# Kernel tuning notes

Measured on AMD Instinct MI355X. Metric: run time of the kernel, lower is better.

## Reference

```python
"""Hybrid streaming-encoder residual block (Hymba-style parallel head groups).

Each layer has two sub-layers, each RMS-normalised and adaLN-modulated by a per-sequence
conditioning vector c.
  1. Mixer: one combined input projection feeds two parallel head groups.
     - Forgetting attention (FoX): 8 heads x 128. Softmax logits get a cumulative log-forget-gate
       bias, with a per-frame causal mask.
     - S5 diagonal complex SSM: 64 channel groups x 16 channels. Each group drives one 64-dim
       complex state (ZOH, associative scan). Output Re(C x) + D u, then a GLU.
     Each group's output is RMS-normalised, the two are concatenated, passed through one output
     projection, and added to the residual through an adaLN gate.
  2. Channel mixer: gated MLP with a causal depthwise conv (width 3) on the gate branch before
     SiLU, added to the residual through an adaLN gate.
A final RMSNorm is applied at the end.

Inputs:  x (BATCH, SEQ, D_MODEL) float32, c (BATCH, D_MODEL) float32, plus per-layer parameters
         stacked along a leading DEPTH axis.
Output:  (BATCH, SEQ, D_MODEL).
"""
import math
import jax, jax.numpy as jnp
from jax import lax

D_MODEL = 2048
BATCH = 1
SEQ = 8192
DEPTH = 1

MIX_WIDTH = D_MODEL
ATTN_WIDTH = MIX_WIDTH // 2
HEAD_DIM = 128
N_ATTN_HEADS = ATTN_WIDTH // HEAD_DIM
SSM_WIDTH = MIX_WIDTH - ATTN_WIDTH
SSM_GROUP = 16
N_SSM_GROUPS = SSM_WIDTH // SSM_GROUP
SSM_STATE = 64
IN_WIDTH = 3 * ATTN_WIDTH + N_ATTN_HEADS + SSM_WIDTH
D_FF = 256 * ((8 * D_MODEL // 3 + 255) // 256)
CONV_WIDTH = 3
Q_BLOCK = 128
N_MOD = 6
EPS = 1e-6
DT_MIN = 1e-3
DT_MAX = 1e-1


def rms_norm(x, g):
    xf = x.astype(jnp.float32)
    y = xf * lax.rsqrt(jnp.mean(xf * xf, axis=-1, keepdims=True) + EPS)
    return (y * g.astype(jnp.float32)).astype(x.dtype)


def modulate(h, shift, scale):
    return h * (1 + scale[:, None, :]) + shift[:, None, :]


def forgetting_attention(q, k, v, f_logit):
    """FoX attention.
    q, k, v: (B,S,H,Dh); f_logit: (B,S,H).
    logit[t,s] = q_t.k_s / sqrt(Dh) + sum_{s<j<=t} log sigmoid(f_logit_j), restricted to s <= t.
    The sweep runs over 128-query blocks, each against its causal key prefix.
    """
    B, S, H, Dh = q.shape
    log_f = jax.nn.log_sigmoid(f_logit.astype(jnp.float32))
    cum = jnp.transpose(jnp.cumsum(log_f, axis=1), (0, 2, 1))
    scale = Dh ** -0.5
    outs = []
    for blk in range(S // Q_BLOCK):
        q0 = blk * Q_BLOCK
        q1 = q0 + Q_BLOCK
        qb = q[:, q0:q1]
        kb = k[:, :q1]
        vb = v[:, :q1]
        s = jnp.einsum('bqhd,bkhd->bhqk', qb, kb, preferred_element_type=jnp.float32) * scale
        s = s + (cum[:, :, q0:q1, None] - cum[:, :, None, :q1])
        t_idx = q0 + jnp.arange(Q_BLOCK)
        s_idx = jnp.arange(q1)
        causal = s_idx[None, :] <= t_idx[:, None]
        s = jnp.where(causal, s, -jnp.inf)
        p = jax.nn.softmax(s, axis=-1)
        outs.append(jnp.einsum('bhqk,bkhd->bqhd', p.astype(vb.dtype), vb))
    return jnp.concatenate(outs, axis=1)


def s5_ssm(u, a_re, a_im, log_dt, b_re, b_im, c_re, c_im, d_skip):
    """S5 complex-diagonal SSM, MIMO within each channel group.
    u: (B,S,G*16); a_re, a_im: (G,P); log_dt: (G,); b_*: (G,P,16); c_*: (G,16,P); d_skip: (G,16).
    Discretisation (ZOH): Abar = exp(dt A), Bbar = (Abar - 1) / A * B.
    Recurrence: x_t = Abar x_{t-1} + Bbar u_t.  Output: y_t = Re(C x_t) + D u_t.
    """
    B, S, _ = u.shape
    uf = u.astype(jnp.float32).reshape(B, S, N_SSM_GROUPS, SSM_GROUP)
    a_re = a_re.astype(jnp.float32)
    a_im = a_im.astype(jnp.float32)
    dt = jnp.exp(log_dt.astype(jnp.float32))[:, None]
    mag = jnp.exp(dt * a_re)
    ab_re = mag * jnp.cos(dt * a_im)
    ab_im = mag * jnp.sin(dt * a_im)
    n_re = ab_re - 1
    n_im = ab_im
    den = a_re * a_re + a_im * a_im
    z_re = (n_re * a_re + n_im * a_im) / den
    z_im = (n_im * a_re - n_re * a_im) / den
    bu_re = jnp.einsum('bsgh,gph->bsgp', uf, b_re.astype(jnp.float32))
    bu_im = jnp.einsum('bsgh,gph->bsgp', uf, b_im.astype(jnp.float32))
    e_re = z_re * bu_re - z_im * bu_im
    e_im = z_re * bu_im + z_im * bu_re
    a_re_t = jnp.broadcast_to(ab_re, e_re.shape)
    a_im_t = jnp.broadcast_to(ab_im, e_im.shape)

    def combine(left, right):
        a1r, a1i, b1r, b1i = left
        a2r, a2i, b2r, b2i = right
        return (a2r * a1r - a2i * a1i,
                a2r * a1i + a2i * a1r,
                a2r * b1r - a2i * b1i + b2r,
                a2r * b1i + a2i * b1r + b2i)

    _, _, x_re, x_im = lax.associative_scan(combine, (a_re_t, a_im_t, e_re, e_im), axis=1)
    y = (jnp.einsum('bsgp,ghp->bsgh', x_re, c_re.astype(jnp.float32))
         - jnp.einsum('bsgp,ghp->bsgh', x_im, c_im.astype(jnp.float32))
         + d_skip.astype(jnp.float32) * uf)
    return y.reshape(B, S, SSM_WIDTH).astype(u.dtype)


def causal_dwconv(a, w, bias):
    S = a.shape[1]
    ap = jnp.pad(a, ((0, 0), (CONV_WIDTH - 1, 0), (0, 0)))
    out = bias
    for i in range(CONV_WIDTH):
        out = out + w[i] * ap[:, i:i + S]
    return out


def setup_inputs(seed: int = 0) -> dict:
    key = jax.random.key(seed)
    ks = jax.random.split(key, 32)
    L, D = DEPTH, D_MODEL
    G, P, Hc = N_SSM_GROUPS, SSM_STATE, SSM_GROUP
    nrm = lambda k, shape, s: jax.random.normal(k, shape, jnp.float32) * s
    gain = lambda k, shape: 1.0 + 0.02 * jax.random.normal(k, shape, jnp.float32)
    n_idx = jnp.arange(P, dtype=jnp.float32)
    return {
        "x": nrm(ks[0], (BATCH, SEQ, D), 1.0),
        "c": nrm(ks[1], (BATCH, D), 1.0),
        "w_ada": nrm(ks[2], (L, D, N_MOD * D), 0.5 * D ** -0.5),
        "b_ada": nrm(ks[3], (L, N_MOD * D), 0.02),
        "g_mix": gain(ks[4], (L, D)),
        "w_in": nrm(ks[5], (L, D, IN_WIDTH), D ** -0.5),
        "b_f": 2.0 + 0.5 * jax.random.normal(ks[6], (L, N_ATTN_HEADS), jnp.float32),
        "a_re": -0.5 + nrm(ks[7], (L, G, P), 0.01),
        "a_im": math.pi * n_idx + nrm(ks[8], (L, G, P), 0.01),
        "log_dt": jax.random.uniform(ks[9], (L, G), jnp.float32, math.log(DT_MIN), math.log(DT_MAX)),
        "ssm_b_re": nrm(ks[10], (L, G, P, Hc), (2 * Hc) ** -0.5),
        "ssm_b_im": nrm(ks[11], (L, G, P, Hc), (2 * Hc) ** -0.5),
        "ssm_c_re": nrm(ks[12], (L, G, Hc, P), (2 * P) ** -0.5 * 4.0),
        "ssm_c_im": nrm(ks[13], (L, G, Hc, P), (2 * P) ** -0.5 * 4.0),
        "ssm_d": nrm(ks[14], (L, G, Hc), 0.5),
        "w_glu": nrm(ks[15], (L, SSM_WIDTH, SSM_WIDTH), SSM_WIDTH ** -0.5),
        "b_glu": nrm(ks[16], (L, SSM_WIDTH), 0.02),
        "g_attn_out": gain(ks[17], (L, ATTN_WIDTH)),
        "g_ssm_out": gain(ks[18], (L, SSM_WIDTH)),
        "w_out": nrm(ks[19], (L, MIX_WIDTH, D), MIX_WIDTH ** -0.5),
        "g_ffn": gain(ks[20], (L, D)),
        "w_up": nrm(ks[21], (L, D, 2 * D_FF), D ** -0.5),
        "conv_w": nrm(ks[22], (L, CONV_WIDTH, D_FF), CONV_WIDTH ** -0.5),
        "conv_b": nrm(ks[23], (L, D_FF), 0.02),
        "w_down": nrm(ks[24], (L, D_FF, D), D_FF ** -0.5),
        "g_final": gain(ks[25], (D,)),
    }


def reference(x, c, w_ada, b_ada, g_mix, w_in, b_f, a_re, a_im, log_dt, ssm_b_re, ssm_b_im,
              ssm_c_re, ssm_c_im, ssm_d, w_glu, b_glu, g_attn_out, g_ssm_out, w_out, g_ffn,
              w_up, conv_w, conv_b, w_down, g_final):
    B, S, D = x.shape
    h = x
    cond = jax.nn.silu(c)
    splits = [ATTN_WIDTH, 2 * ATTN_WIDTH, 3 * ATTN_WIDTH, 3 * ATTN_WIDTH + N_ATTN_HEADS]
    for l in range(DEPTH):
        mod = cond @ w_ada[l] + b_ada[l]
        sh1, sc1, gt1, sh2, sc2, gt2 = jnp.split(mod, N_MOD, axis=-1)

        hn = modulate(rms_norm(h, g_mix[l]), sh1, sc1)
        proj = hn @ w_in[l]
        q, k, v, f_logit, u = jnp.split(proj, splits, axis=-1)
        q = q.reshape(B, S, N_ATTN_HEADS, HEAD_DIM)
        k = k.reshape(B, S, N_ATTN_HEADS, HEAD_DIM)
        v = v.reshape(B, S, N_ATTN_HEADS, HEAD_DIM)
        attn = forgetting_attention(q, k, v, f_logit + b_f[l]).reshape(B, S, ATTN_WIDTH)

        y = s5_ssm(u, a_re[l], a_im[l], log_dt[l], ssm_b_re[l], ssm_b_im[l],
                   ssm_c_re[l], ssm_c_im[l], ssm_d[l])
        y = jax.nn.gelu(y)
        y = y * jax.nn.sigmoid(y @ w_glu[l] + b_glu[l])

        mixed = jnp.concatenate([rms_norm(attn, g_attn_out[l]), rms_norm(y, g_ssm_out[l])], axis=-1)
        h = h + gt1[:, None, :] * (mixed @ w_out[l])

        hn = modulate(rms_norm(h, g_ffn[l]), sh2, sc2)
        up = hn @ w_up[l]
        a_br, b_br = jnp.split(up, 2, axis=-1)
        a_br = causal_dwconv(a_br, conv_w[l], conv_b[l])
        h = h + gt2[:, None, :] * ((jax.nn.silu(a_br) * b_br) @ w_down[l])
    return rms_norm(h, g_final)
```

## Files before the change

### kernel.hip

```cpp
#include <hip/hip_runtime.h>
#include <hip/hip_cooperative_groups.h>
#include <cstdio>
#include <cstdint>
namespace cg = cooperative_groups;

constexpr int SEQ = 8192, DM = 2048, AW = 1024, HD = 128, NH = 8, SW = 1024, NG = 64, GCH = 16, NP = 64, INW = 4104, DFF = 5632;
constexpr int CL = 32, NCH = SEQ / CL;
constexpr int KA = CL * GCH + 2 * NP;
constexpr float EPS = 1e-6f;
constexpr size_t MiB = 1u << 20, KiB = 1024;
constexpr size_t WS_CTL = 0, CTL_ZERO_BYTES = 1 * MiB;
constexpr size_t WS_NRM = 512 * KiB;
constexpr size_t WS_MODP = 1 * MiB;
constexpr size_t WS_MOD = 2 * MiB;
constexpr size_t WS_LF = 2 * MiB + 64 * KiB;
constexpr size_t WS_CBR = 2 * MiB + 320 * KiB;
constexpr size_t WS_P32 = 2 * MiB + 576 * KiB;
constexpr size_t WS_SSQ = 3 * MiB;
constexpr size_t WS_SSQ2 = 4 * MiB;
constexpr size_t WS_WDT = 8 * MiB;
constexpr size_t WS_W1T = 30 * MiB;
constexpr size_t WS_WGT = 46 * MiB;
constexpr size_t WS_WOT = 48 * MiB;
constexpr size_t WS_WUT = 56 * MiB;
constexpr size_t WS_GC = 100 * MiB;
constexpr size_t WS_WEND = 140 * MiB;
constexpr size_t WS_AALL = 156 * MiB;
constexpr size_t WS_QKV = 176 * MiB;
constexpr size_t WS_YB = 224 * MiB;
constexpr size_t WS_MIX = 240 * MiB;
constexpr size_t WS_HN = 280 * MiB;
constexpr size_t WS_ABUF = 100 * MiB;
constexpr size_t WS_BBUF = 188 * MiB;
constexpr size_t WS_END = 312 * MiB;
static_assert(WS_ABUF + (size_t)SEQ * DFF * 2 <= WS_BBUF && WS_BBUF + (size_t)SEQ * DFF * 2 <= WS_HN && WS_HN + (size_t)SEQ * DM * 2 <= WS_END, "ws map");
static_assert(WS_WUT + (size_t)2 * DFF * DM * 2 <= WS_GC && WS_GC + (size_t)NG * 512 * KA * 2 <= WS_WEND && WS_WEND + (size_t)NG * 256 * 512 * 2 <= WS_AALL && WS_AALL + (size_t)NG * 256 * KA * 2 <= WS_QKV, "ws map 2");
static_assert(WS_QKV + (size_t)3 * SEQ * AW * 2 <= WS_YB && WS_YB + (size_t)SEQ * SW * 2 <= WS_MIX && WS_MIX + (size_t)SEQ * DM * 2 <= WS_HN, "ws map 3");
static_assert(WS_WDT + (size_t)DM * DFF * 2 <= WS_W1T && WS_W1T + (size_t)4096 * DM * 2 <= WS_WGT && WS_WOT + (size_t)DM * DM * 2 <= WS_WUT, "ws map 4");
constexpr int LDS_BYTES = 147456;
constexpr int RING_BYTES = 131072;

typedef float f32x4_t __attribute__((ext_vector_type(4)));
typedef unsigned u32x4_t __attribute__((ext_vector_type(4)));
typedef unsigned u32x2_t __attribute__((ext_vector_type(2)));
__device__ __forceinline__ float bf_lo(unsigned w) { return __uint_as_float(w << 16); }
__device__ __forceinline__ float bf_hi(unsigned w) { return __uint_as_float(w & 0xffff0000u); }
__device__ __forceinline__ float fast_sigmoid(float z) { return __builtin_amdgcn_rcpf(1.0f + __builtin_amdgcn_exp2f(-1.4426950408889634f * z)); }
__device__ __forceinline__ float gelu_tanh(float v) { const float z = 1.5957691216057308f * (v + 0.044715f * v * v * v); return v * fast_sigmoid(z); }

namespace pg8 {
#define PG8_LAS __attribute__((address_space(3)))
typedef unsigned short bf16_t;
typedef short bf16x8 __attribute__((ext_vector_type(8)));
typedef float f32x4 __attribute__((ext_vector_type(4)));
typedef unsigned u32x4 __attribute__((ext_vector_type(4)));
constexpr int BM = 256, BK = 64, HALF = 128, HTB = HALF * BK * 2  , STAGE_BYTES = 8 * HTB, NXCD = 8, WGM = 8;

__host__ __device__ __forceinline__ int lds_byte(int r, int c) { const int st = (r >> 4) * 2 + (c >> 5), rr = r & 15, cc = c & 31, ob = rr * 64 + cc * 2; return st * 1024 + (ob ^ (((ob >> 9) & 1) << 5)); }
__host__ __device__ __forceinline__ void stage_rc(int b, int& R, int& C) { const int st = b / 1024, sb = b % 1024, swz = sb ^ (((sb >> 9) & 1) << 5); R = (st >> 1) * 16 + swz / 64; C = (st & 1) * 32 + (swz % 64) / 2; }
__host__ __device__ __forceinline__ int perm32(int rho) { const int n = rho >> 4, i = rho & 15; return 8 * (i >> 2) + 4 * n + (i & 3); }

struct Unit { int pm, pn; };
struct Gemm { const bf16_t* A; const bf16_t* Bt; int M, N, K, lda, ldb; };

struct StaticOrder {
    int nM, nN, nwg, G, c;
    __host__ __device__ void init(int M, int N, int G_, int c_) { nM = M / BM; nN = N / BM; nwg = nM * nN; G = G_; c = c_; }
    __host__ __device__ bool next(int i, Unit& u) const {
        const long L = (long)i * G + c; if (L >= nwg) return false;
        int wgid = (int)L; { const int q = nwg / NXCD, r = nwg % NXCD, xcd = wgid % NXCD, off = wgid / NXCD; wgid = (xcd < r ? xcd * (q + 1) : r * (q + 1) + (xcd - r) * q) + off; }
        const int nig = WGM * nN, gid = wgid / nig, fm = gid * WGM, gsz = (nM - fm) < WGM ? (nM - fm) : WGM;
        u.pm = fm + ((wgid % nig) % gsz); u.pn = (wgid % nig) / gsz; return true;
    }
    __device__ __forceinline__ void a_ready(const Unit&) const {}
    __device__ __forceinline__ void done(const Unit&) const {}
};


template <class Epi, class Sched, bool ALIGN_EPI = false, bool SP2 = false>
__device__ __forceinline__ void gemm_phase(PG8_LAS unsigned char* lds, const Gemm g, const Sched& S, const Epi& E, const int wv  ) {
    int tid_ = wv * 64 + ((int)__builtin_amdgcn_mbcnt_hi(~0u, __builtin_amdgcn_mbcnt_lo(~0u, 0u))); asm volatile("" : "+v"(tid_));
    const int tid = tid_, wid = __builtin_amdgcn_readfirstlane(tid >> 6), lane = tid & 63, wr = wid >> 2, wc = wid & 3, fr = lane & 15, fq = lane >> 4;
    const int K = g.K, nt = K / BK;
    unsigned voffA[2], voffB[2];
#pragma unroll
    for (int i = 0; i < 2; ++i) { int R, C; stage_rc(tid * 16 + i * 8192, R, C); const int Rb = Epi::PERM ? ((R & ~31) + perm32(R & 31)) : R;
        voffA[i] = (unsigned)(R * g.lda + C) * 2u; voffB[i] = (unsigned)(Rb * g.ldb + C) * 2u; }
    const size_t kstep = (size_t)(BK * 2);
    const size_t hstepA = (size_t)HALF * g.lda * 2, hstepB = (size_t)HALF * g.ldb * 2;
    const size_t tstepA = 2 * hstepA, tstepB = 2 * hstepB;
    const unsigned ldsw = (unsigned)wid * 1024u;
    const int aoff = lds_byte(wr * 64 + fr, fq * 8), boff = lds_byte(wc * 32 + fr, fq * 8);
#define PG8_SA(b, h) (((b) * 2 + (h)) * HTB)
#define PG8_SB(b, h) ((4 + (b) * 2 + (h)) * HTB)
#define PG8_STAGE(bufoff, gbase, voff) do { _Pragma("unroll") for (int _i = 0; _i < 2; ++_i) \
        __builtin_amdgcn_global_load_lds((const unsigned*)((const char*)(gbase) + (voff)[_i]), (PG8_LAS unsigned*)(lds + (bufoff) + ldsw + _i * 8192), 16, 0, 0); } while (0)
#define PG8_LDA(dst, b, h) do { _Pragma("unroll") for (int m = 0; m < 4; ++m) _Pragma("unroll") for (int k = 0; k < 2; ++k) dst[m][k] = *(const PG8_LAS bf16x8*)(lds + PG8_SA(b, h) + aoff + m * 2048 + k * 1024); } while (0)
#define PG8_LDB(dst, b, h) do { _Pragma("unroll") for (int n = 0; n < 2; ++n) _Pragma("unroll") for (int k = 0; k < 2; ++k) dst[n][k] = *(const PG8_LAS bf16x8*)(lds + PG8_SB(b, h) + boff + n * 2048 + k * 1024); } while (0)
#define PG8_MMA(ai, bj, At, Bt) do { __builtin_amdgcn_s_setprio(1); _Pragma("unroll") for (int m = 0; m < 4; ++m) _Pragma("unroll") for (int n = 0; n < 2; ++n) _Pragma("unroll") for (int k = 0; k < 2; ++k) \
        acc[ai][bj][m][n] = __builtin_amdgcn_mfma_f32_16x16x32_bf16(Bt[n][k], At[m][k], acc[ai][bj][m][n], 0, 0, 0); __builtin_amdgcn_s_setprio(0); } while (0)
#define PG8_WAIT_V(n) asm volatile("s_waitcnt vmcnt(" #n ")" ::: "memory")
#define PG8_WAIT_L(n) asm volatile("s_waitcnt lgkmcnt(" #n ")" ::: "memory")
#define PG8_BAR __builtin_amdgcn_s_barrier()
#define PG8_SCHED __builtin_amdgcn_sched_barrier(0)
    Unit cur, nxt; int ui = 0;
    if (!S.next(0, cur)) return;
    f32x4 acc[2][2][4][2];
#pragma unroll
    for (int a = 0; a < 2; ++a)
#pragma unroll
        for (int b = 0; b < 2; ++b)
#pragma unroll
            for (int m = 0; m < 4; ++m)
#pragma unroll
                for (int n = 0; n < 2; ++n) acc[a][b][m][n] = (f32x4){0.f, 0.f, 0.f, 0.f};
    bf16x8 At[4][2], B0[2][2], B1[2][2];
    const char* cA = (const char*)g.A + (size_t)cur.pm * tstepA; const char* cB = (const char*)g.Bt + (size_t)cur.pn * tstepB;
    S.a_ready(cur);
    if constexpr (SP2) {
        PG8_STAGE(PG8_SB(0, 0), cB, voffB); PG8_STAGE(PG8_SB(0, 1), cB + hstepB, voffB); PG8_STAGE(PG8_SA(0, 0), cA, voffA); PG8_STAGE(PG8_SA(0, 1), cA + hstepA, voffA);
        if (wr == 1) PG8_BAR;
// ... 29 lines not shown
            } else {
            PG8_LDB(B0, 0, 0); PG8_SCHED; PG8_LDA(At, 0, 0); PG8_STAGE(PG8_SA(1, 1), a1 + hstepA, voffA);
            PG8_WAIT_L(8); PG8_BAR; PG8_WAIT_L(0); PG8_MMA(0, 0, At, B0); PG8_BAR; PG8_SCHED;
            PG8_LDB(B1, 0, 1); PG8_STAGE(PG8_SB(0, 0), b2, voffB);
            PG8_BAR; PG8_WAIT_L(0); PG8_MMA(0, 1, At, B1); PG8_BAR;
            PG8_LDA(At, 0, 1); PG8_STAGE(PG8_SA(0, 0), a2, voffA);
            PG8_BAR; PG8_WAIT_L(0); PG8_MMA(1, 0, At, B0); PG8_BAR; PG8_SCHED;
            PG8_STAGE(PG8_SB(0, 1), b2 + hstepB, voffB);
            PG8_WAIT_V(6); PG8_BAR; PG8_MMA(1, 1, At, B1); PG8_BAR;
            PG8_LDB(B0, 1, 0); PG8_SCHED; PG8_LDA(At, 1, 0); PG8_STAGE(PG8_SA(0, 1), a2 + hstepA, voffA);
            PG8_WAIT_L(8); PG8_BAR; PG8_WAIT_L(0); PG8_MMA(0, 0, At, B0); PG8_BAR; PG8_SCHED;
            PG8_LDB(B1, 1, 1); PG8_STAGE(PG8_SB(1, 0), b3, voffB);
            PG8_BAR; PG8_WAIT_L(0); PG8_MMA(0, 1, At, B1); PG8_BAR;
            PG8_LDA(At, 1, 1); PG8_STAGE(PG8_SA(1, 0), a3, voffA);
            PG8_BAR; PG8_WAIT_L(0); PG8_MMA(1, 0, At, B0); PG8_BAR; PG8_SCHED;
            PG8_STAGE(PG8_SB(1, 1), b3 + hstepB, voffB);
            PG8_WAIT_V(6); PG8_BAR; PG8_MMA(1, 1, At, B1); PG8_BAR;
            }
        }
        if constexpr (ALIGN_EPI) { if (wr == 0) PG8_BAR; }
        if constexpr (!Epi::AFTER_DRAIN) { E(acc, cur, wr, wc, fr, fq); S.done(cur); }
        if (!has_next) break;
#pragma unroll
        for (int a = 0; a < 2; ++a)
#pragma unroll
            for (int b = 0; b < 2; ++b)
#pragma unroll
                for (int m = 0; m < 4; ++m)
#pragma unroll
                    for (int n = 0; n < 2; ++n) acc[a][b][m][n] = (f32x4){0.f, 0.f, 0.f, 0.f};
        cur = nxt; cA = nA; cB = nB; ++ui;
        if constexpr (ALIGN_EPI) { if (wr == 1) PG8_BAR; }
    }
    PG8_WAIT_V(0);
    if constexpr (!ALIGN_EPI) { if (wr == 0) PG8_BAR; }
    PG8_BAR;
    if constexpr (Epi::AFTER_DRAIN) { E.fused(acc, cur, wr, wc, fr, fq, lds, wid, lane); S.done(cur); }
#undef PG8_SA
#undef PG8_SB
#undef PG8_STAGE
#undef PG8_LDA
#undef PG8_LDB
#undef PG8_MMA
#undef PG8_WAIT_V
#undef PG8_WAIT_L
#undef PG8_BAR
#undef PG8_SCHED
}
__device__ __forceinline__ unsigned cvt_pk_bf16(float lo, float hi) { unsigned r; asm volatile("v_cvt_pk_bf16_f32 %0, %1, %2" : "=v"(r) : "v"(lo), "v"(hi)); return r; }
__device__ __forceinline__ u32x4 pack8(const f32x4 a, const f32x4 b) { u32x4 w; w.x = cvt_pk_bf16(a[0], a[1]); w.y = cvt_pk_bf16(a[2], a[3]); w.z = cvt_pk_bf16(b[0], b[1]); w.w = cvt_pk_bf16(b[2], b[3]); return w; }

struct CarryOrder {
    int G, c;
    __device__ bool next(int i, Unit& u) const { const int L = i * G + c; if (L >= NG) return false; u.pm = L; u.pn = L; return true; }
    __device__ __forceinline__ void a_ready(const Unit&) const {}
    __device__ __forceinline__ void done(const Unit&) const {}
};
struct ChunkOrder {
    int G, c;
    __device__ bool next(int i, Unit& u) const { const int L = i * G + c; if (L >= 2 * NG) return false; u.pm = L >> 1; u.pn = L; return true; }
    __device__ __forceinline__ void a_ready(const Unit&) const {}
    __device__ __forceinline__ void done(const Unit&) const {}
};

struct EpiQKVU {
    static constexpr bool PERM = true, AFTER_DRAIN = false, MIDK = false;
    bf16_t* QKV; bf16_t* AALL;
    __device__ __forceinline__ void mid(f32x4 (&)[2][2][4][2], const Unit&, int, int) const {}
    __device__ __forceinline__ void operator()(const f32x4 (&acc)[2][2][4][2], const Unit& u, int wr, int wc, int fr, int fq) const {
        const int row0 = u.pm * BM + wr * 64 + fr;
#pragma unroll
        for (int bj = 0; bj < 2; ++bj) {
            const int ct = u.pn * BM + bj * HALF, cw = wc * 32 + 8 * fq;
            if (ct < 3072) {
                const int which = ct >> 10, head = (ct & 1023) >> 7;
                bf16_t* base = QKV + (size_t)(which * NH + head) * SEQ * HD + cw;
#pragma unroll
                for (int ai = 0; ai < 2; ++ai)
#pragma unroll
                    for (int m = 0; m < 4; ++m) { const int row = row0 + ai * HALF + m * 16; *(u32x4*)(base + (size_t)row * HD) = pack8(acc[ai][bj][m][0], acc[ai][bj][m][1]); }
            } else {
                const int cu = ct - 3072 + cw, g = cu >> 4, i0 = cu & 15;
#pragma unroll
                for (int ai = 0; ai < 2; ++ai)
#pragma unroll
                    for (int m = 0; m < 4; ++m) { const int row = row0 + ai * HALF + m * 16;
                        *(u32x4*)(AALL + ((size_t)(g * NCH + (row >> 5)) * KA + (row & 31) * GCH + i0)) = pack8(acc[ai][bj][m][0], acc[ai][bj][m][1]); }
            }
        }
    }
};

struct EpiCarry {
    static constexpr bool PERM = false, AFTER_DRAIN = true, MIDK = false;
    bf16_t* AALL; const float* P32;
    __device__ __forceinline__ void mid(f32x4 (&)[2][2][4][2], const Unit&, int, int) const {}
    __device__ __forceinline__ void operator()(const f32x4 (&)[2][2][4][2], const Unit&, int, int, int, int) const {}
    __device__ __forceinline__ void fused(f32x4 (&acc)[2][2][4][2], const Unit& u, int wr, int wc, int fr, int fq, PG8_LAS unsigned char* lds, int wid, int lane) const {
        PG8_LAS float* sS = (PG8_LAS float*)lds;
#pragma unroll
        for (int ai = 0; ai < 2; ++ai)
#pragma unroll
            for (int m = 0; m < 4; ++m) { const int r = ai * HALF + wr * 64 + m * 16 + fr;
#pragma unroll
                for (int n = 0; n < 2; ++n) *(PG8_LAS f32x4*)(sS + r * 128 + wc * 32 + 16 * n + 4 * fq) = acc[ai][0][m][n]; }
        asm volatile("s_waitcnt lgkmcnt(0)" ::: "memory"); __builtin_amdgcn_s_barrier(); asm volatile("" ::: "memory");
        if (wid == 0) {
            const int g = u.pm, p = lane;
            const float pr = P32[(g * NP + p) * 2], pi = P32[(g * NP + p) * 2 + 1];
            float xr = 0.f, xi = 0.f;
            bf16_t* dst = AALL + (size_t)g * NCH * KA + CL * GCH + p;
            for (int c = 0; c < NCH; ++c) {
                const unsigned w = cvt_pk_bf16(xr, xi);
// ... 50 lines not shown
#pragma unroll
                    for (int e = 0; e < 4; ++e) { ya[e] *= fast_sigmoid(za[e]); yb[e] *= fast_sigmoid(zb[e]); s += ya[e] * ya[e] + yb[e] * yb[e]; }
                    ss[ai][m] += s;
                    *(u32x4*)(MIX + (size_t)row * DM + SW + col0) = pack8(ya, yb); } }
#pragma unroll
        for (int ai = 0; ai < 2; ++ai)
#pragma unroll
            for (int m = 0; m < 4; ++m) { float s = ss[ai][m]; s += __shfl_xor(s, 16); s += __shfl_xor(s, 32);
                if (fq == 0) SSQ[(size_t)(row0 + ai * HALF + m * 16) * 32 + 8 + u.pn * 4 + wc] = s; }
    }
};

struct EpiWout {
    static constexpr bool PERM = false, AFTER_DRAIN = false, MIDK = true;
    const PG8_LAS float* rtab;
    const float* X; const float* gt1; float* OUT;
    static __device__ __forceinline__ void rstds(const float* SSQ, int row, float& ra, float& rs) {
        const f32x4* p = (const f32x4*)(SSQ + (size_t)row * 32);
        const f32x4 a0 = p[0], a1 = p[1], s0 = p[2], s1 = p[3], s2 = p[4], s3 = p[5];
        const float sa = (a0[0] + a0[1]) + (a0[2] + a0[3]) + (a1[0] + a1[1]) + (a1[2] + a1[3]);
        const f32x4 st = (s0 + s1) + (s2 + s3); const float ssum = (st[0] + st[1]) + (st[2] + st[3]);
        ra = 1.0f / sqrtf(sa * (1.0f / AW) + EPS); rs = 1.0f / sqrtf(ssum * (1.0f / SW) + EPS);
    }
    __device__ __forceinline__ void mid(f32x4 (&acc)[2][2][4][2], const Unit& u, int wr, int fr) const {
#pragma unroll
        for (int ai = 0; ai < 2; ++ai)
#pragma unroll
            for (int m = 0; m < 4; ++m) { const float f = rtab[2 * (ai * HALF + wr * 64 + m * 16 + fr)];
#pragma unroll
                for (int bj = 0; bj < 2; ++bj)
#pragma unroll
                    for (int n = 0; n < 2; ++n) acc[ai][bj][m][n] *= f; }
    }
    __device__ __forceinline__ void operator()(const f32x4 (&acc)[2][2][4][2], const Unit& u, int wr, int wc, int fr, int fq) const {
        const int col0 = u.pn * BM + wc * 32 + 4 * fq;
        f32x4 gv[2][2];
#pragma unroll
        for (int bj = 0; bj < 2; ++bj)
#pragma unroll
            for (int n = 0; n < 2; ++n) gv[bj][n] = *(const f32x4*)(gt1 + col0 + bj * HALF + n * 16);
#pragma unroll
        for (int ai = 0; ai < 2; ++ai)
#pragma unroll
            for (int m = 0; m < 4; ++m) { const int rl = ai * HALF + wr * 64 + m * 16 + fr, row = u.pm * BM + rl; const float rs = rtab[2 * rl + 1];
                const size_t off = (size_t)row * DM + col0;
#pragma unroll
                for (int bj = 0; bj < 2; ++bj)
#pragma unroll
                    for (int n = 0; n < 2; ++n) { const f32x4 xv = *(const f32x4*)(X + off + bj * HALF + n * 16);
                        *(f32x4*)(OUT + off + bj * HALF + n * 16) = xv + gv[bj][n] * (acc[ai][bj][m][n] * rs); } }
    }
};

struct EpiUp {
    static constexpr bool PERM = true, AFTER_DRAIN = false, MIDK = false;
    bf16_t* ABUF; bf16_t* BBUF;
    __device__ __forceinline__ void mid(f32x4 (&)[2][2][4][2], const Unit&, int, int) const {}
    __device__ __forceinline__ void operator()(const f32x4 (&acc)[2][2][4][2], const Unit& u, int wr, int wc, int fr, int fq) const {
        const int row0 = u.pm * BM + wr * 64 + fr, col0 = u.pn * HALF + wc * 32 + 8 * fq;
#pragma unroll
        for (int bj = 0; bj < 2; ++bj) { bf16_t* base = (bj == 0 ? ABUF : BBUF) + col0;
#pragma unroll
            for (int ai = 0; ai < 2; ++ai)
#pragma unroll
                for (int m = 0; m < 4; ++m) { const int row = row0 + ai * HALF + m * 16; *(u32x4*)(base + (size_t)row * DFF) = pack8(acc[ai][bj][m][0], acc[ai][bj][m][1]); } }
    }
};

struct EpiDown {
    static constexpr bool PERM = false, AFTER_DRAIN = false, MIDK = false;
    const float* gt2; float* OUT; float* SSQ2;
    __device__ __forceinline__ void mid(f32x4 (&)[2][2][4][2], const Unit&, int, int) const {}
    __device__ __forceinline__ void operator()(const f32x4 (&acc)[2][2][4][2], const Unit& u, int wr, int wc, int fr, int fq) const {
        const int col0 = u.pn * BM + wc * 32 + 4 * fq;
        f32x4 gv[2][2];
#pragma unroll
        for (int bj = 0; bj < 2; ++bj)
#pragma unroll
            for (int n = 0; n < 2; ++n) gv[bj][n] = *(const f32x4*)(gt2 + col0 + bj * HALF + n * 16);
#pragma unroll
        for (int ai = 0; ai < 2; ++ai)
#pragma unroll
            for (int m = 0; m < 4; ++m) { const int row = u.pm * BM + ai * HALF + wr * 64 + m * 16 + fr; const size_t off = (size_t)row * DM + col0; float s = 0.f;
#pragma unroll
                for (int bj = 0; bj < 2; ++bj)
#pragma unroll
                    for (int n = 0; n < 2; ++n) { const f32x4 hv = *(const f32x4*)(OUT + off + bj * HALF + n * 16);
                        const f32x4 o = hv + gv[bj][n] * acc[ai][bj][m][n]; s += (o[0] * o[0] + o[1] * o[1]) + (o[2] * o[2] + o[3] * o[3]);
                        *(f32x4*)(OUT + off + bj * HALF + n * 16) = o; }
                s += __shfl_xor(s, 16); s += __shfl_xor(s, 32);
                if (fq == 0) SSQ2[(size_t)row * 32 + u.pn * 4 + wc] = s; }
    }
};
}
#include <hip/hip_bf16.h>
namespace att {
#define BIAS_LAS __attribute__((address_space(3)))
using bf16 = __hip_bfloat16;
typedef short bf16x8 __attribute__((ext_vector_type(8)));
typedef short s16x4 __attribute__((ext_vector_type(4)));
typedef float f32x16 __attribute__((ext_vector_type(16)));
typedef float f32x4 __attribute__((ext_vector_type(4)));
typedef unsigned u32x4 __attribute__((ext_vector_type(4)));
template <class A, class Bt> struct same_t { static constexpr bool v = false; };
template <class A> struct same_t<A, A> { static constexpr bool v = true; };
constexpr int D = 128, LDO = 2048;
constexpr float SCALE = 0.08838834764831845f;
constexpr float THR = 8.f;
constexpr bool WSKIP = false;
constexpr bool SEAM_PREFETCH = false;
constexpr int NW = 8, QBLK = 32, KVBLK = 64, QB = NW * QBLK;
constexpr int SHM_V = KVBLK * D * 2, SHM_K = KVBLK * D * 2;
constexpr int ATT_LDS = 2 * SHM_V + 2 * SHM_K + NW * 64 * 4;
constexpr int BIAS_OFF = 69632;
#define KSWZ(row, colB) ((row) * 256 + ((colB) ^ (((row) & 7) << 4)))
#define SBAR() __builtin_amdgcn_sched_barrier(0)
__device__ __forceinline__ int v_st(int k, int c) { const int kk = (k & ~0xC) | ((k & 4) << 1) | ((k & 8) >> 1); return ((kk >> 3) * 4 + (c >> 5)) * 512 + ((kk & 7) * 32 + (c & 31)) * 2; }
__device__ __forceinline__ int v_rd_base(int lane) { return ((lane & 3) << 3) | (((lane >> 2) & 3) << 6) | (((lane >> 4) & 1) << 5) | (((lane >> 5) & 1) << 8); }
// ... 547 lines not shown
            const float thr = 1131.4f + 2.02f * qk + 1.0f;
            const int jlo = __syncthreads_count((tid < P0 / 64) && (CBR[head * SEQ + P0] - CBR[head * SEQ + 64 * tid + 63] > thr));
            for (int k = 64 * jlo + tid * 4; k < P0 + att::QB; k += 2048) *(BIAS_LAS f32x4_t*)(bias + (k - 64 * jlo)) = *(const f32x4_t*)(CBR + head * SEQ + k);
            __syncthreads();
            att::BlockRef<abf, abf> cur;
            cur.Q = (const abf*)QKV + ((size_t)(0 * NH + head) * SEQ + P0) * HD; cur.K = (const abf*)QKV + (size_t)(1 * NH + head) * SEQ * HD; cur.V = (const abf*)QKV + (size_t)(2 * NH + head) * SEQ * HD;
            cur.O = (abf*)MIX + (size_t)P0 * DM + head * HD; cur.P0 = P0; cur.JLO = jlo; cur.SSQ = SSQB + (size_t)P0 * 32 + head;
#ifndef NO_ATT
            att::causal_swa_prime<abf, abf>(cur, 1 << 30, ldsg, Sm, wave);
            att::causal_swa_block<abf, abf>(cur, cur, SEQ, 1 << 30, ldsg, Sm, bias, wave);
#endif
        }
        asm volatile("s_waitcnt vmcnt(0)" ::: "memory");
        __syncthreads();
        pg8::Gemm g{AALL, GC, NG * NCH, NG * 512, KA, KA, KA}; pg8::ChunkOrder S{G, G - 1 - bid};
        pg8::EpiY E{YB};
#ifndef NO_G3
        pg8::gemm_phase<pg8::EpiY, pg8::ChunkOrder, true, true>(lds, g, S, E, wave);
#endif
    }
    GRID_BAR();

    {
        pg8::Gemm g{YB, WGT, SEQ, SW, SW, SW, SW}; pg8::StaticOrder S; S.init(SEQ, SW, G, bid);
        pg8::EpiGlu E{YB, MIX, a.in[16], SSQB};
#ifndef NO_G4
        pg8::gemm_phase<pg8::EpiGlu, pg8::StaticOrder, true, true>(lds, g, S, E, wave);
#endif
    }
    GRID_BAR();

    {
        pg8::Gemm g{MIX, WOT, SEQ, DM, DM, DM, DM}; pg8::StaticOrder S; S.init(SEQ, DM, G, bid);
        LAS float* rtab = (LAS float*)(lds + RING_BYTES);
        { pg8::Unit u0; if (S.next(0, u0) && tid < 256) { float ra, rs; pg8::EpiWout::rstds(SSQB, u0.pm * 256 + tid, ra, rs); rtab[2 * tid] = ra / rs; rtab[2 * tid + 1] = rs; } }
        __syncthreads();
        pg8::EpiWout E{rtab, XIN, MOD + 2 * DM, OUT};
#ifndef NO_G5
        pg8::gemm_phase<pg8::EpiWout, pg8::StaticOrder, true, true>(lds, g, S, E, wave);
#endif
    }
    GRID_BAR();

    {
        LAS float* gs = (LAS float*)lds; LAS float* shv = gs + DM; const float* g_ffn = a.in[20];
        for (int k = tid; k < DM; k += 512) { gs[k] = g_ffn[k] * (1.0f + MOD[4 * DM + k]); shv[k] = MOD[3 * DM + k]; }
        __syncthreads();
        for (int row = gw; row < SEQ; row += NGW) { f32x4_t v[8]; norm_mod_row(OUT + (size_t)row * DM, HN + (size_t)row * DM, gs, shv, lane, v); }
    }
    GRID_BAR();

    {
        pg8::Gemm g{HN, WUT, SEQ, 2 * DFF, DM, DM, DM}; pg8::StaticOrder S; S.init(SEQ, 2 * DFF, G, bid);
        pg8::EpiUp E{ABUF, BBUF};
#ifndef NO_G6
        pg8::gemm_phase<pg8::EpiUp, pg8::StaticOrder, true, true>(lds, g, S, E, wave);
#endif
    }
    GRID_BAR();

    {
        const float* cw = a.in[22]; const float* cbias = a.in[23];
        constexpr int NCC = DFF / 8, NRB = SEQ / 16;
        for (int id = bid * 512 + tid; id < NRB * NCC; id += G * 512) {
            const int rb = id / NCC, cc = id - rb * NCC, col = cc * 8, t0 = rb * 16;
            float w0[8], w1[8], w2[8], cb[8], am2[8], am1[8];
#pragma unroll
            for (int q = 0; q < 2; ++q) { const f32x4_t u0 = *(const f32x4_t*)(cw + col + 4 * q), u1 = *(const f32x4_t*)(cw + DFF + col + 4 * q), u2 = *(const f32x4_t*)(cw + 2 * DFF + col + 4 * q), u3 = *(const f32x4_t*)(cbias + col + 4 * q);
#pragma unroll
                for (int e = 0; e < 4; ++e) { w0[4 * q + e] = u0[e]; w1[4 * q + e] = u1[e]; w2[4 * q + e] = u2[e]; cb[4 * q + e] = u3[e]; } }
#pragma unroll
            for (int e = 0; e < 8; ++e) { am2[e] = 0.f; am1[e] = 0.f; }
            if (t0 > 0) { const u32x4_t p2 = *(const u32x4_t*)(ABUF + (size_t)(t0 - 2) * DFF + col), p1 = *(const u32x4_t*)(ABUF + (size_t)(t0 - 1) * DFF + col);
                am2[0] = bf_lo(p2.x); am2[1] = bf_hi(p2.x); am2[2] = bf_lo(p2.y); am2[3] = bf_hi(p2.y); am2[4] = bf_lo(p2.z); am2[5] = bf_hi(p2.z); am2[6] = bf_lo(p2.w); am2[7] = bf_hi(p2.w);
                am1[0] = bf_lo(p1.x); am1[1] = bf_hi(p1.x); am1[2] = bf_lo(p1.y); am1[3] = bf_hi(p1.y); am1[4] = bf_lo(p1.z); am1[5] = bf_hi(p1.z); am1[6] = bf_lo(p1.w); am1[7] = bf_hi(p1.w); }
            for (int r = 0; r < 16; ++r) {
                const size_t off = (size_t)(t0 + r) * DFF + col;
                const u32x4_t pa = *(const u32x4_t*)(ABUF + off), pb = *(const u32x4_t*)(BBUF + off);
                float av[8], bv[8], gv[8];
                av[0] = bf_lo(pa.x); av[1] = bf_hi(pa.x); av[2] = bf_lo(pa.y); av[3] = bf_hi(pa.y); av[4] = bf_lo(pa.z); av[5] = bf_hi(pa.z); av[6] = bf_lo(pa.w); av[7] = bf_hi(pa.w);
                bv[0] = bf_lo(pb.x); bv[1] = bf_hi(pb.x); bv[2] = bf_lo(pb.y); bv[3] = bf_hi(pb.y); bv[4] = bf_lo(pb.z); bv[5] = bf_hi(pb.z); bv[6] = bf_lo(pb.w); bv[7] = bf_hi(pb.w);
#pragma unroll
                for (int e = 0; e < 8; ++e) { const float cv = cb[e] + w0[e] * am2[e] + w1[e] * am1[e] + w2[e] * av[e]; gv[e] = cv * fast_sigmoid(cv) * bv[e]; am2[e] = am1[e]; am1[e] = av[e]; }
                u32x4_t o; o.x = pk2(gv[0], gv[1]); o.y = pk2(gv[2], gv[3]); o.z = pk2(gv[4], gv[5]); o.w = pk2(gv[6], gv[7]);
                *(u32x4_t*)(BBUF + off) = o;
            }
        }
    }
    GRID_BAR();

    {
        pg8::Gemm g{BBUF, WDT, SEQ, DM, DFF, DFF, DFF}; pg8::StaticOrder S; S.init(SEQ, DM, G, bid);
        pg8::EpiDown E{MOD + 5 * DM, OUT, SSQ2B};
#ifndef NO_G7
        pg8::gemm_phase<pg8::EpiDown, pg8::StaticOrder, true, true>(lds, g, S, E, wave);
#endif
    }
    GRID_BAR();

    {
        const float* gf = a.in[25];
        for (int row = gw; row < SEQ; row += NGW) {
            const float part = lane < 32 ? SSQ2B[(size_t)row * 32 + lane] : 0.f;
            const float rstd = 1.0f / sqrtf(wave_sum(part) * (1.0f / DM) + EPS);
            f32x4_t* orow = (f32x4_t*)(OUT + (size_t)row * DM) + lane; const f32x4_t* g4 = (const f32x4_t*)gf + lane;
#pragma unroll
            for (int j = 0; j < 8; ++j) orow[64 * j] = orow[64 * j] * rstd * g4[64 * j];
        }
    }
}

extern "C" void kernel_launch(void* const* d_in, const int* in_sizes, int n_in, void* d_out, int out_size, void* d_ws, size_t ws_size, hipStream_t stream) {
    static int grid = 0;
    if (grid == 0) {
        if (n_in != 26 || out_size != SEQ * DM || ws_size < WS_END) { fprintf(stderr, "kernel_launch: unexpected shapes (n_in %d out %d ws %zu)\n", n_in, out_size, ws_size); grid = -1; return; }
        int dev = 0, cus = 0, per_cu = 0;
        (void)hipGetDevice(&dev); (void)hipDeviceGetAttribute(&cus, hipDeviceAttributeMultiprocessorCount, dev);
        if (hipFuncSetAttribute((const void*)fwd_kernel, hipFuncAttributeMaxDynamicSharedMemorySize, LDS_BYTES) != hipSuccess) { fprintf(stderr, "kernel_launch: hipFuncSetAttribute failed\n"); grid = -1; return; }
        if (hipOccupancyMaxActiveBlocksPerMultiprocessor(&per_cu, (const void*)fwd_kernel, 512, LDS_BYTES) != hipSuccess || per_cu < 1) { fprintf(stderr, "kernel_launch: occupancy query gave %d\n", per_cu); per_cu = 1; }
        (void)hipGetLastError();
        grid = cus;
        if (grid > 256) grid = 256;
    }
    if (grid < 0) return;
    (void)hipMemsetAsync((char*)d_ws + WS_CTL, 0, CTL_ZERO_BYTES, stream);
    Args a{};
    for (int i = 0; i < 26; ++i) a.in[i] = (const float*)d_in[i];
    a.out = (float*)d_out; a.ws = (unsigned char*)d_ws;
    void* args[] = {&a};
    hipError_t e = hipLaunchCooperativeKernel((const void*)fwd_kernel, dim3(grid), dim3(512), args, LDS_BYTES, stream);
    if (e != hipSuccess) fprintf(stderr, "cooperative launch failed: %s (grid %d)\n", hipGetErrorString(e), grid);
}
```

Before: 1.152 ms.

## Fuse causal depthwise conv and SiLU gating into up-projection GEMM epilogue

The up-projection epilogue now applies the width-3 causal conv, SiLU and gate multiply directly on the accumulators. It gets neighbouring rows through DPP lane rotations and an LDS exchange between wave rows. Only the gated product is written, in bf16, so the separate ABUF write and the elementwise pass that re-read both branches go away. Rows at the 256-row tile edges are stored as fp32 halos, and a small fix-up pass recomputes the first two rows of each tile after the grid barrier. This adds epilogue register pressure and an extra in-epilogue barrier, and some helpers are also marked forceinline.

```diff
diff --git a/kernel.hip b/kernel.hip
--- a/kernel.hip
+++ b/kernel.hip
@@ -32,8 +32,9 @@
 constexpr size_t WS_HN = 280 * MiB;
 constexpr size_t WS_ABUF = 100 * MiB;
 constexpr size_t WS_BBUF = 188 * MiB;
-constexpr size_t WS_END = 312 * MiB;
-static_assert(WS_ABUF + (size_t)SEQ * DFF * 2 <= WS_BBUF && WS_BBUF + (size_t)SEQ * DFF * 2 <= WS_HN && WS_HN + (size_t)SEQ * DM * 2 <= WS_END, "ws map");
+constexpr size_t WS_HALO = 312 * MiB;
+constexpr size_t WS_END = 318 * MiB;
+static_assert(WS_ABUF + (size_t)SEQ * DFF * 2 <= WS_BBUF && WS_BBUF + (size_t)SEQ * DFF * 2 <= WS_HN && WS_HN + (size_t)SEQ * DM * 2 <= WS_HALO && WS_HALO + (size_t)32 * 6 * DFF * 4 <= WS_END, "ws map");
 static_assert(WS_WUT + (size_t)2 * DFF * DM * 2 <= WS_GC && WS_GC + (size_t)NG * 512 * KA * 2 <= WS_WEND && WS_WEND + (size_t)NG * 256 * 512 * 2 <= WS_AALL && WS_AALL + (size_t)NG * 256 * KA * 2 <= WS_QKV, "ws map 2");
 static_assert(WS_QKV + (size_t)3 * SEQ * AW * 2 <= WS_YB && WS_YB + (size_t)SEQ * SW * 2 <= WS_MIX && WS_MIX + (size_t)SEQ * DM * 2 <= WS_HN, "ws map 3");
 static_assert(WS_WDT + (size_t)DM * DFF * 2 <= WS_W1T && WS_W1T + (size_t)4096 * DM * 2 <= WS_WGT && WS_WOT + (size_t)DM * DM * 2 <= WS_WUT, "ws map 4");
@@ -65,8 +66,8 @@
 
 struct StaticOrder {
     int nM, nN, nwg, G, c;
-    __host__ __device__ void init(int M, int N, int G_, int c_) { nM = M / BM; nN = N / BM; nwg = nM * nN; G = G_; c = c_; }
-    __host__ __device__ bool next(int i, Unit& u) const {
+    __host__ __device__ __forceinline__ void init(int M, int N, int G_, int c_) { nM = M / BM; nN = N / BM; nwg = nM * nN; G = G_; c = c_; }
+    __host__ __device__ __forceinline__ bool next(int i, Unit& u) const {
         const long L = (long)i * G + c; if (L >= nwg) return false;
         int wgid = (int)L; { const int q = nwg / NXCD, r = nwg % NXCD, xcd = wgid % NXCD, off = wgid / NXCD; wgid = (xcd < r ? xcd * (q + 1) : r * (q + 1) + (xcd - r) * q) + off; }
         const int nig = WGM * nN, gid = wgid / nig, fm = gid * WGM, gsz = (nM - fm) < WGM ? (nM - fm) : WGM;
@@ -202,13 +203,13 @@
 
 struct CarryOrder {
     int G, c;
-    __device__ bool next(int i, Unit& u) const { const int L = i * G + c; if (L >= NG) return false; u.pm = L; u.pn = L; return true; }
+    __device__ __forceinline__ bool next(int i, Unit& u) const { const int L = i * G + c; if (L >= NG) return false; u.pm = L; u.pn = L; return true; }
     __device__ __forceinline__ void a_ready(const Unit&) const {}
     __device__ __forceinline__ void done(const Unit&) const {}
 };
 struct ChunkOrder {
     int G, c;
-    __device__ bool next(int i, Unit& u) const { const int L = i * G + c; if (L >= 2 * NG) return false; u.pm = L >> 1; u.pn = L; return true; }
+    __device__ __forceinline__ bool next(int i, Unit& u) const { const int L = i * G + c; if (L >= 2 * NG) return false; u.pm = L >> 1; u.pn = L; return true; }
     __device__ __forceinline__ void a_ready(const Unit&) const {}
     __device__ __forceinline__ void done(const Unit&) const {}
 };
@@ -365,18 +366,50 @@
     }
 };
 
-struct EpiUp {
+__device__ __forceinline__ float dpp_ror1(float v) { return __int_as_float(__builtin_amdgcn_update_dpp(0, __float_as_int(v), 0x121, 0xf, 0xf, false)); }
+__device__ __forceinline__ float dpp_ror2(float v) { return __int_as_float(__builtin_amdgcn_update_dpp(0, __float_as_int(v), 0x122, 0xf, 0xf, false)); }
+struct EpiUpConv {
     static constexpr bool PERM = true, AFTER_DRAIN = false, MIDK = false;
-    bf16_t* ABUF; bf16_t* BBUF;
+    bf16_t* GB; float* HALO; const float* cw; const float* cbias; PG8_LAS float* xch;
     __device__ __forceinline__ void mid(f32x4 (&)[2][2][4][2], const Unit&, int, int) const {}
     __device__ __forceinline__ void operator()(const f32x4 (&acc)[2][2][4][2], const Unit& u, int wr, int wc, int fr, int fq) const {
-        const int row0 = u.pm * BM + wr * 64 + fr, col0 = u.pn * HALF + wc * 32 + 8 * fq;
-#pragma unroll
-        for (int bj = 0; bj < 2; ++bj) { bf16_t* base = (bj == 0 ? ABUF : BBUF) + col0;
-#pragma unroll
-            for (int ai = 0; ai < 2; ++ai)
-#pragma unroll
-                for (int m = 0; m < 4; ++m) { const int row = row0 + ai * HALF + m * 16; *(u32x4*)(base + (size_t)row * DFF) = pack8(acc[ai][bj][m][0], acc[ai][bj][m][1]); } }
+        const int col0 = u.pn * HALF + wc * 32 + 8 * fq;
+        if (fr >= 14) {
+#pragma unroll
+            for (int ai = 0; ai < 2; ++ai) { PG8_LAS float* d = xch + ((((ai * 2 + wr) * 4 + wc) * 2 + (fr - 14)) * 4 + fq) * 8;
+                *(PG8_LAS f32x4*)d = acc[ai][0][3][0]; *(PG8_LAS f32x4*)(d + 4) = acc[ai][0][3][1]; }
+            if (wr == 1) { float* h = HALO + ((size_t)u.pm * 6 + (fr - 14)) * DFF + col0; *(f32x4*)h = acc[1][0][3][0]; *(f32x4*)(h + 4) = acc[1][0][3][1]; }
+        }
+        if (wr == 0 && fr < 2) { float* h = HALO + ((size_t)u.pm * 6 + 2 + fr) * DFF + col0; *(f32x4*)h = acc[0][0][0][0]; *(f32x4*)(h + 4) = acc[0][0][0][1];
+            h += 2 * DFF; *(f32x4*)h = acc[0][1][0][0]; *(f32x4*)(h + 4) = acc[0][1][0][1]; }
+        asm volatile("s_waitcnt lgkmcnt(0)" ::: "memory"); __builtin_amdgcn_s_barrier(); asm volatile("" ::: "memory");
+        float w0[8], w1[8], w2[8], cb[8];
+#pragma unroll
+        for (int q = 0; q < 2; ++q) { const f32x4 u0 = *(const f32x4*)(cw + col0 + 4 * q), u1 = *(const f32x4*)(cw + DFF + col0 + 4 * q), u2 = *(const f32x4*)(cw + 2 * DFF + col0 + 4 * q), u3 = *(const f32x4*)(cbias + col0 + 4 * q);
+#pragma unroll
+            for (int e = 0; e < 4; ++e) { w0[4 * q + e] = u0[e]; w1[4 * q + e] = u1[e]; w2[4 * q + e] = u2[e]; cb[4 * q + e] = u3[e]; } }
+#pragma unroll
+        for (int ai = 0; ai < 2; ++ai) {
+            f32x4 pg0 = {0.f, 0.f, 0.f, 0.f}, pg1 = {0.f, 0.f, 0.f, 0.f};
+            if (wr == 1 || ai == 1) { const int pai = (wr == 1) ? ai : 0, pwr = (wr == 1) ? 0 : 1;
+                const PG8_LAS float* s = xch + ((((pai * 2 + pwr) * 4 + wc) * 2 + (fr & 1)) * 4 + fq) * 8; pg0 = *(const PG8_LAS f32x4*)s; pg1 = *(const PG8_LAS f32x4*)(s + 4); }
+#pragma unroll
+            for (int m = 0; m < 4; ++m) {
+                const f32x4 a0 = acc[ai][0][m][0], a1 = acc[ai][0][m][1], b0 = acc[ai][1][m][0], b1 = acc[ai][1][m][1];
+                const f32x4 q0 = (m == 0) ? pg0 : acc[ai][0][m > 0 ? m - 1 : 0][0], q1 = (m == 0) ? pg1 : acc[ai][0][m > 0 ? m - 1 : 0][1];
+                f32x4 g0, g1;
+#pragma unroll
+                for (int e = 0; e < 4; ++e) {
+                    const float r1a = dpp_ror1(a0[e]), r1qa = dpp_ror1(q0[e]), r2a = dpp_ror2(a0[e]), r2qa = dpp_ror2(q0[e]);
+                    const float r1b = dpp_ror1(a1[e]), r1qb = dpp_ror1(q1[e]), r2b = dpp_ror2(a1[e]), r2qb = dpp_ror2(q1[e]);
+                    const float p1a = (fr >= 1) ? r1a : r1qa, p2a = (fr >= 2) ? r2a : r2qa, p1b = (fr >= 1) ? r1b : r1qb, p2b = (fr >= 2) ? r2b : r2qb;
+                    const float ca = cb[e] + w0[e] * p2a + w1[e] * p1a + w2[e] * a0[e], cc = cb[4 + e] + w0[4 + e] * p2b + w1[4 + e] * p1b + w2[4 + e] * a1[e];
+                    g0[e] = ca * fast_sigmoid(ca) * b0[e]; g1[e] = cc * fast_sigmoid(cc) * b1[e];
+                }
+                const int row = u.pm * BM + ai * HALF + wr * 64 + m * 16 + fr;
+                *(u32x4*)(GB + (size_t)row * DFF + col0) = pack8(g0, g1);
+            }
+        }
     }
 };
 
@@ -1030,39 +1063,29 @@
 
     {
         pg8::Gemm g{HN, WUT, SEQ, 2 * DFF, DM, DM, DM}; pg8::StaticOrder S; S.init(SEQ, 2 * DFF, G, bid);
-        pg8::EpiUp E{ABUF, BBUF};
+        pg8::EpiUpConv E{BBUF, (float*)(ws + WS_HALO), a.in[22], a.in[23], (LAS float*)(lds + RING_BYTES + 2048)};
 #ifndef NO_G6
-        pg8::gemm_phase<pg8::EpiUp, pg8::StaticOrder, true, true>(lds, g, S, E, wave);
+        pg8::gemm_phase<pg8::EpiUpConv, pg8::StaticOrder, true, true>(lds, g, S, E, wave);
 #endif
     }
     GRID_BAR();
 
     {
-        const float* cw = a.in[22]; const float* cbias = a.in[23];
-        constexpr int NCC = DFF / 8, NRB = SEQ / 16;
-        for (int id = bid * 512 + tid; id < NRB * NCC; id += G * 512) {
-            const int rb = id / NCC, cc = id - rb * NCC, col = cc * 8, t0 = rb * 16;
-            float w0[8], w1[8], w2[8], cb[8], am2[8], am1[8];
+        const float* cw = a.in[22]; const float* cbias = a.in[23]; const float* HALO = (const float*)(ws + WS_HALO);
+        constexpr int NCC = DFF / 8;
+        for (int id = bid * 512 + tid; id < 31 * 2 * NCC; id += G * 512) {
+            const int cc = id % NCC, rr = id / NCC, r = rr & 1, pm = 1 + (rr >> 1), col = cc * 8;
+            const float* hm2 = HALO + ((size_t)(pm - 1) * 6 + r) * DFF + col;
+            const float* hm1 = r == 0 ? HALO + ((size_t)(pm - 1) * 6 + 1) * DFF + col : HALO + ((size_t)pm * 6 + 2) * DFF + col;
+            const float* hc = HALO + ((size_t)pm * 6 + 2 + r) * DFF + col; const float* hb = HALO + ((size_t)pm * 6 + 4 + r) * DFF + col;
+            float gv[8];
 #pragma unroll
             for (int q = 0; q < 2; ++q) { const f32x4_t u0 = *(const f32x4_t*)(cw + col + 4 * q), u1 = *(const f32x4_t*)(cw + DFF + col + 4 * q), u2 = *(const f32x4_t*)(cw + 2 * DFF + col + 4 * q), u3 = *(const f32x4_t*)(cbias + col + 4 * q);
-#pragma unroll
-                for (int e = 0; e < 4; ++e) { w0[4 * q + e] = u0[e]; w1[4 * q + e] = u1[e]; w2[4 * q + e] = u2[e]; cb[4 * q + e] = u3[e]; } }
-#pragma unroll
-            for (int e = 0; e < 8; ++e) { am2[e] = 0.f; am1[e] = 0.f; }
-            if (t0 > 0) { const u32x4_t p2 = *(const u32x4_t*)(ABUF + (size_t)(t0 - 2) * DFF + col), p1 = *(const u32x4_t*)(ABUF + (size_t)(t0 - 1) * DFF + col);
-                am2[0] = bf_lo(p2.x); am2[1] = bf_hi(p2.x); am2[2] = bf_lo(p2.y); am2[3] = bf_hi(p2.y); am2[4] = bf_lo(p2.z); am2[5] = bf_hi(p2.z); am2[6] = bf_lo(p2.w); am2[7] = bf_hi(p2.w);
-                am1[0] = bf_lo(p1.x); am1[1] = bf_hi(p1.x); am1[2] = bf_lo(p1.y); am1[3] = bf_hi(p1.y); am1[4] = bf_lo(p1.z); am1[5] = bf_hi(p1.z); am1[6] = bf_lo(p1.w); am1[7] = bf_hi(p1.w); }
-            for (int r = 0; r < 16; ++r) {
-                const size_t off = (size_t)(t0 + r) * DFF + col;
-                const u32x4_t pa = *(const u32x4_t*)(ABUF + off), pb = *(const u32x4_t*)(BBUF + off);
-                float av[8], bv[8], gv[8];
-                av[0] = bf_lo(pa.x); av[1] = bf_hi(pa.x); av[2] = bf_lo(pa.y); av[3] = bf_hi(pa.y); av[4] = bf_lo(pa.z); av[5] = bf_hi(pa.z); av[6] = bf_lo(pa.w); av[7] = bf_hi(pa.w);
-                bv[0] = bf_lo(pb.x); bv[1] = bf_hi(pb.x); bv[2] = bf_lo(pb.y); bv[3] = bf_hi(pb.y); bv[4] = bf_lo(pb.z); bv[5] = bf_hi(pb.z); bv[6] = bf_lo(pb.w); bv[7] = bf_hi(pb.w);
-#pragma unroll
-                for (int e = 0; e < 8; ++e) { const float cv = cb[e] + w0[e] * am2[e] + w1[e] * am1[e] + w2[e] * av[e]; gv[e] = cv * fast_sigmoid(cv) * bv[e]; am2[e] = am1[e]; am1[e] = av[e]; }
-                u32x4_t o; o.x = pk2(gv[0], gv[1]); o.y = pk2(gv[2], gv[3]); o.z = pk2(gv[4], gv[5]); o.w = pk2(gv[6], gv[7]);
-                *(u32x4_t*)(BBUF + off) = o;
-            }
+                const f32x4_t am2 = *(const f32x4_t*)(hm2 + 4 * q), am1 = *(const f32x4_t*)(hm1 + 4 * q), ac = *(const f32x4_t*)(hc + 4 * q), bv = *(const f32x4_t*)(hb + 4 * q);
+#pragma unroll
+                for (int e = 0; e < 4; ++e) { const float cv = u3[e] + u0[e] * am2[e] + u1[e] * am1[e] + u2[e] * ac[e]; gv[4 * q + e] = cv * fast_sigmoid(cv) * bv[e]; } }
+            u32x4_t o; o.x = pk2(gv[0], gv[1]); o.y = pk2(gv[2], gv[3]); o.z = pk2(gv[4], gv[5]); o.w = pk2(gv[6], gv[7]);
+            *(u32x4_t*)(BBUF + (size_t)(pm * 256 + r) * DFF + col) = o;
         }
     }
     GRID_BAR();
```

Result: faster. 1.101 ms (-4.4%).
